# Performance work log

Hardware: AMD Instinct MI355X
Metric: run time of the kernel (lower is better)

The kernel has to match this reference:

```python
"""Hybrid decoder layer with parallel head groups (Hymba-style integration).

One pre-RMSNorm feeds a single combined input projection whose columns are
partitioned between two causal token mixers:
  A) gated DeltaNet (short causal conv on q/k/v, per-head decay, chunked WY form)
  B) LongNet-style dilated sliding-window attention with (window, dilation) pairs
     (128,1), (512,4), (2048,16), QK-norm and a T5 relative-position bias; the
     three dilation patterns are combined by their softmax denominators.
Each branch is widened Mamba-block style with a SiLU gate of its own width; the
branch outputs are concatenated over head groups and passed through one output
projection back into the residual stream.

Inputs : x (BATCH, SEQ, D_MODEL) float32 plus per-layer parameters (leading DEPTH
         axis) and one relative-bias table (ATT_HEADS, N_BUCKETS) shared by all layers.
Output : (BATCH, SEQ, D_MODEL)
"""
import math
import jax, jax.numpy as jnp
from jax import lax
import numpy as np

D_MODEL = 1024
BATCH = 8
SEQ = 4096
DEPTH = 1

D_DN = 512
DN_HEADS = 4
DN_HEAD_DIM = 128
CONV_WIDTH = 4
CHUNK = 64
D_ATT = 512
ATT_HEADS = 8
ATT_HEAD_DIM = 64
DILATED_PATTERNS = ((128, 1), (512, 4), (2048, 16))
N_BUCKETS = 32
MAX_DISTANCE = 2048
D_MIX = D_DN + D_ATT
D_IN = 4 * D_DN + 2 * DN_HEADS + 4 * D_ATT
EPS = 1e-6


def rms_norm(x, w):
    xf = x.astype(jnp.float32)
    return xf * lax.rsqrt(jnp.mean(xf * xf, axis=-1, keepdims=True) + EPS) * w.astype(jnp.float32)


def l2_norm(x):
    return x * lax.rsqrt(jnp.sum(x * x, axis=-1, keepdims=True) + EPS)


def split_heads(t, n_heads):
    b, s, _ = t.shape
    return t.reshape(b, s, n_heads, -1).transpose(0, 2, 1, 3)


def causal_depthwise_conv(u, w):
    """u: (B,S,C), w: (K,C); y_t = sum_i w[i] * u_{t-(K-1)+i}."""
    k_width = w.shape[0]
    s = u.shape[1]
    up = jnp.pad(u, ((0, 0), (k_width - 1, 0), (0, 0)))
    y = up[:, 0:s] * w[0]
    for i in range(1, k_width):
        y = y + up[:, i:i + s] * w[i]
    return y


def gated_delta_rule(q, k, v, g, beta):
    """Chunked gated delta rule.
    S_t = exp(g_t) (I - beta_t k_t k_t^T) S_{t-1} + beta_t k_t v_t^T,  o_t = S_t^T q_t.
    q,k: (B,H,S,dk) L2-normalised; v: (B,H,S,dv); g: (B,H,S) log decay; beta: (B,H,S).
    """
    b, h, s, dk = q.shape
    dv = v.shape[-1]
    n = s // CHUNK
    q = q * (dk ** -0.5)
    qc = q.reshape(b, h, n, CHUNK, dk)
    kc = k.reshape(b, h, n, CHUNK, dk)
    vc = v.reshape(b, h, n, CHUNK, dv)
    bc = beta.reshape(b, h, n, CHUNK)
    gc = jnp.cumsum(g.reshape(b, h, n, CHUNK), axis=-1)
    tril_incl = np.tril(np.ones((CHUNK, CHUNK), dtype=bool))
    tril_strict = np.tril(np.ones((CHUNK, CHUNK), dtype=bool), -1)
    diff = gc[..., :, None] - gc[..., None, :]
    decay = jnp.exp(jnp.where(tril_incl, diff, -jnp.inf))
    kb = kc * bc[..., None]
    a_mat = jnp.where(tril_strict, jnp.einsum('bhnid,bhnjd->bhnij', kb, kc) * decay, 0.0)
    l_mat = a_mat + jnp.eye(CHUNK, dtype=a_mat.dtype)
    u = lax.linalg.triangular_solve(l_mat, vc * bc[..., None], left_side=True, lower=True, unit_diagonal=True)
    w = lax.linalg.triangular_solve(l_mat, kb * jnp.exp(gc)[..., None], left_side=True, lower=True, unit_diagonal=True)
    attn_intra = jnp.einsum('bhnid,bhnjd->bhnij', qc, kc) * decay
    q_dec = qc * jnp.exp(gc)[..., None]
    k_tail = kc * jnp.exp(gc[..., -1:] - gc)[..., None]
    g_last = jnp.exp(gc[..., -1])
    xs = tuple(jnp.moveaxis(t, 2, 0) for t in (attn_intra, q_dec, k_tail, u, w, g_last))

    def step(state, inp):
        a_i, qd_i, kt_i, u_i, w_i, gl_i = inp
        v_new = u_i - jnp.einsum('bhck,bhkv->bhcv', w_i, state)
        o_i = jnp.einsum('bhck,bhkv->bhcv', qd_i, state) + jnp.einsum('bhij,bhjv->bhiv', a_i, v_new)
        state = state * gl_i[..., None, None] + jnp.einsum('bhck,bhcv->bhkv', kt_i, v_new)
        return state, o_i

    s0 = jnp.zeros((b, h, dk, dv), jnp.float32)
    _, o = lax.scan(step, s0, xs)
    return jnp.moveaxis(o, 0, 2).reshape(b, h, s, dv)


def t5_bucket(dist):
    """Causal T5 relative-position bucket for non-negative token distances (static numpy)."""
    max_exact = N_BUCKETS // 2
    d = np.maximum(dist, 1).astype(np.float64)
    large = max_exact + (np.log(d / max_exact) / math.log(MAX_DISTANCE / max_exact)
                         * (N_BUCKETS - max_exact)).astype(np.int32)
    large = np.minimum(large, N_BUCKETS - 1)
    return np.where(dist < max_exact, dist, large).astype(np.int32)


def dilated_pattern(q, k, v, rel_bias, window, dilation):
    """Query t attends to keys t - j*dilation, j = 0..window/dilation (causal).
    Keys are gathered by stride: positions are split into `dilation` residue classes,
    within which the pattern is a contiguous band of window/dilation steps, swept in
    blocks of that size (current block + previous block).
    q,k,v: (B,H,S,hd). Returns out (B,H,S,hd) and log softmax denominator (B,H,S).
    """
    b, h, s, hd = q.shape
    r = dilation
    l_sub = s // r
    w_steps = window // r
    blk = w_steps
    n_blk = -(-l_sub // blk)
    l_pad = n_blk * blk

    def to_blocks(t):
        t = t.reshape(b, h, l_sub, r, hd).transpose(0, 1, 3, 2, 4)
        t = jnp.pad(t, ((0, 0), (0, 0), (0, 0), (0, l_pad - l_sub), (0, 0)))
        return t.reshape(b, h, r, n_blk, blk, hd)

    def with_prev(t):
        prev = jnp.pad(t, ((0, 0), (0, 0), (0, 0), (1, 0), (0, 0), (0, 0)))[:, :, :, :-1]
        return jnp.concatenate([prev, t], axis=4)

    qb = to_blocks(q)
    kw = with_prev(to_blocks(k))
    vw = with_prev(to_blocks(v))
    qi = np.arange(blk)[:, None]
    kj = np.arange(2 * blk)[None, :]
    step = qi - kj + blk
    band = (step >= 0) & (step <= w_steps)
    key_idx = np.arange(n_blk)[:, None, None] * blk + kj[None] - blk
    mask = band[None] & (key_idx >= 0)
    buckets = t5_bucket(np.clip(step, 0, None) * r)
    bias = rel_bias.astype(jnp.float32)[:, buckets]
    scores = jnp.einsum('bhrnqd,bhrnkd->bhrnqk', qb, kw).astype(jnp.float32) + bias[:, None, None]
    scores = jnp.where(mask, scores, -jnp.inf)
    lse = jax.nn.logsumexp(scores, axis=-1)
    p = jnp.exp(scores - lse[..., None])
    o = jnp.einsum('bhrnqk,bhrnkd->bhrnqd', p, vw.astype(jnp.float32))
    o = o.reshape(b, h, r, l_pad, hd)[:, :, :, :l_sub].transpose(0, 1, 3, 2, 4).reshape(b, h, s, hd)
    lse = lse.reshape(b, h, r, l_pad)[:, :, :, :l_sub].transpose(0, 1, 3, 2).reshape(b, h, s)
    return o, lse


def deltanet_branch(qkv, z, b_proj, a_proj, conv_w, a_log, dt_bias, dn_norm_w):
    bsz, s, _ = qkv.shape
    qkv = jax.nn.silu(causal_depthwise_conv(qkv.astype(jnp.float32), conv_w.astype(jnp.float32)))
    q, k, v = jnp.split(qkv, 3, axis=-1)
    q = l2_norm(split_heads(q, DN_HEADS))
    k = l2_norm(split_heads(k, DN_HEADS))
    v = split_heads(v, DN_HEADS)
    beta = jax.nn.sigmoid(b_proj.astype(jnp.float32)).transpose(0, 2, 1)
    g = -jnp.exp(a_log.astype(jnp.float32)) * jax.nn.softplus(a_proj.astype(jnp.float32) + dt_bias.astype(jnp.float32))
    g = g.transpose(0, 2, 1)
    o = gated_delta_rule(q, k, v, g, beta)
    o = rms_norm(o, dn_norm_w).transpose(0, 2, 1, 3).reshape(bsz, s, D_DN)
    return o * jax.nn.silu(z.astype(jnp.float32))


def dilated_attention_branch(qkv, gate, q_norm_w, k_norm_w, rel_bias):
    bsz, s, _ = qkv.shape
    q, k, v = jnp.split(qkv, 3, axis=-1)
    q = rms_norm(split_heads(q, ATT_HEADS), q_norm_w) * (ATT_HEAD_DIM ** -0.5)
    k = rms_norm(split_heads(k, ATT_HEADS), k_norm_w)
    v = split_heads(v, ATT_HEADS).astype(jnp.float32)
    outs, lses = [], []
    for window, dilation in DILATED_PATTERNS:
        o_p, lse_p = dilated_pattern(q, k, v, rel_bias, window, dilation)
        outs.append(o_p)
        lses.append(lse_p)
    wts = jax.nn.softmax(jnp.stack(lses), axis=0)
    o = jnp.sum(wts[..., None] * jnp.stack(outs), axis=0)
    o = o.transpose(0, 2, 1, 3).reshape(bsz, s, D_ATT)
    return o * jax.nn.silu(gate.astype(jnp.float32))


def hybrid_layer(x, norm_w, w_in, conv_w, a_log, dt_bias, dn_norm_w, q_norm_w, k_norm_w, rel_bias, w_out):
    h = rms_norm(x, norm_w).astype(x.dtype)
    proj = h @ w_in
    cuts = [3 * D_DN, 4 * D_DN, 4 * D_DN + DN_HEADS, 4 * D_DN + 2 * DN_HEADS,
            4 * D_DN + 2 * DN_HEADS + 3 * D_ATT]
    qkv_dn, z_dn, b_dn, a_dn, qkv_att, gate_att = jnp.split(proj, cuts, axis=-1)
    y_dn = deltanet_branch(qkv_dn, z_dn, b_dn, a_dn, conv_w, a_log, dt_bias, dn_norm_w)
    y_att = dilated_attention_branch(qkv_att, gate_att, q_norm_w, k_norm_w, rel_bias)
    mixed = jnp.concatenate([y_dn, y_att], axis=-1).astype(x.dtype)
    return x + mixed @ w_out


def setup_inputs(seed: int = 0) -> dict:
    key = jax.random.key(seed)
    ks = jax.random.split(key, 11)
    x = jax.random.normal(ks[0], (BATCH, SEQ, D_MODEL), jnp.float32)
    norm_w = 1.0 + 0.1 * jax.random.normal(ks[1], (DEPTH, D_MODEL), jnp.float32)
    w_in = jax.random.normal(ks[2], (DEPTH, D_MODEL, D_IN), jnp.float32) * (D_MODEL ** -0.5)
    conv_w = jax.random.normal(ks[3], (DEPTH, CONV_WIDTH, 3 * D_DN), jnp.float32) * (CONV_WIDTH ** -0.5)
    a_log = jnp.log(jax.random.uniform(ks[4], (DEPTH, DN_HEADS), jnp.float32, minval=1.0, maxval=16.0))
    dt = jnp.exp(jax.random.uniform(ks[5], (DEPTH, DN_HEADS), jnp.float32,
                                    minval=math.log(1e-3), maxval=math.log(1e-1)))
    dt_bias = dt + jnp.log(-jnp.expm1(-dt))
    dn_norm_w = 1.0 + 0.1 * jax.random.normal(ks[6], (DEPTH, DN_HEAD_DIM), jnp.float32)
    q_norm_w = 1.0 + 0.1 * jax.random.normal(ks[7], (DEPTH, ATT_HEAD_DIM), jnp.float32)
    k_norm_w = 1.0 + 0.1 * jax.random.normal(ks[8], (DEPTH, ATT_HEAD_DIM), jnp.float32)
    rel_bias = 0.5 * jax.random.normal(ks[9], (ATT_HEADS, N_BUCKETS), jnp.float32)
    w_out = jax.random.normal(ks[10], (DEPTH, D_MIX, D_MODEL), jnp.float32) * (D_MIX ** -0.5)
    return {"x": x, "norm_w": norm_w, "w_in": w_in, "conv_w": conv_w, "a_log": a_log,
            "dt_bias": dt_bias, "dn_norm_w": dn_norm_w, "q_norm_w": q_norm_w,
            "k_norm_w": k_norm_w, "rel_bias": rel_bias, "w_out": w_out}


def reference(x, norm_w, w_in, conv_w, a_log, dt_bias, dn_norm_w, q_norm_w, k_norm_w, rel_bias, w_out):
    for layer in range(DEPTH):
        x = hybrid_layer(x, norm_w[layer], w_in[layer], conv_w[layer], a_log[layer], dt_bias[layer],
                         dn_norm_w[layer], q_norm_w[layer], k_norm_w[layer], rel_bias, w_out[layer])
    return x
```

## Files before the change

### kernel.hip

```cpp
#include <hip/hip_runtime.h>
#include <hip/hip_cooperative_groups.h>
#include <cstdint>
#include <cstdio>
namespace cg = cooperative_groups;

typedef unsigned short bf16_t;
typedef short bf16x8 __attribute__((ext_vector_type(8)));
typedef float f32x4 __attribute__((ext_vector_type(4)));
typedef float f32x16 __attribute__((ext_vector_type(16)));
typedef unsigned u32x4_t __attribute__((ext_vector_type(4)));
typedef unsigned u32x2_t __attribute__((ext_vector_type(2)));
typedef __bf16 bf16x2_t __attribute__((ext_vector_type(2)));
typedef float f32x2_t __attribute__((ext_vector_type(2)));
#define LDSP __attribute__((address_space(3)))

constexpr int NB = 8, SEQ = 4096, DM = 1024, MROWS = NB * SEQ;
constexpr int DIN = 4104, NPK = 4096;
constexpr int ATH = 8;
constexpr float EPS = 1e-6f;
constexpr size_t MiB = (size_t)1 << 20;

constexpr size_t OFF_R0 = 0;
constexpr size_t OFF_XN = OFF_R0, OFF_DNQ = OFF_R0, OFF_DNK = OFF_R0 + 32 * MiB, OFF_MIXED = OFF_R0;
constexpr size_t OFF_WTIN = 64 * MiB;
constexpr size_t OFF_WTOUT = 72 * MiB;
constexpr size_t OFF_BETA = 74 * MiB;
constexpr size_t OFF_G = OFF_BETA + MiB / 2;
constexpr size_t OFF_GCUM = 75 * MiB;
constexpr size_t OFF_R3 = 76 * MiB;
constexpr size_t OFF_PROJDN = OFF_R3, OFF_ATTP = OFF_R3  , OFF_LSE = OFF_R3 + 96 * MiB  ;
constexpr size_t OFF_Z = 176 * MiB;
constexpr size_t OFF_AQ = 208 * MiB;
constexpr size_t OFF_AK = 240 * MiB;
constexpr size_t OFF_AV = 272 * MiB;
constexpr size_t OFF_GATE = 304 * MiB;
constexpr size_t OFF_KNT = 336 * MiB;
constexpr size_t OFF_VIMG = 368 * MiB;
constexpr size_t OFF_T = 400 * MiB;
constexpr size_t OFF_ATTN = 416 * MiB;
constexpr size_t OFF_ODN = 432 * MiB;
constexpr size_t WS_NEED = 464 * MiB;

__device__ __forceinline__ bf16_t f2bf(float f) { unsigned u = __float_as_uint(f); u += 0x7FFFu + ((u >> 16) & 1u); return (bf16_t)(u >> 16); }
__device__ __forceinline__ float bf2f(bf16_t b) { return __uint_as_float(((unsigned)b) << 16); }
__device__ __forceinline__ float wave_sum(float v) {
#pragma unroll
    for (int o = 32; o >= 1; o >>= 1) v += __shfl_xor(v, o);
    return v;
}
__device__ __forceinline__ float wave_max(float v) {
#pragma unroll
    for (int o = 32; o >= 1; o >>= 1) v = fmaxf(v, __shfl_xor(v, o));
    return v;
}
__device__ __forceinline__ float silu_f(float y) { return y / (1.0f + __expf(-y)); }
__device__ __forceinline__ unsigned pk_bf16(float lo, float hi) { f32x2_t v = {lo, hi}; return __builtin_bit_cast(unsigned, __builtin_convertvector(v, bf16x2_t)); }
__device__ __forceinline__ float bflo(unsigned u) { return __uint_as_float(u << 16); }
__device__ __forceinline__ float bfhi(unsigned u) { return __uint_as_float(u & 0xFFFF0000u); }
__host__ __device__ __forceinline__ int crow(int i, int hh) { return (i & 3) + 8 * (i >> 2) + 4 * hh; }
__host__ __device__ __forceinline__ int perm16(int x) { return (x & ~12) | ((x & 4) << 1) | ((x & 8) >> 1); }
#define MFMA32(a, b, c) __builtin_amdgcn_mfma_f32_32x32x16_bf16((a), (b), (c), 0, 0, 0)
// ... 321 lines not shown
        unsigned kpk[8][1]; bf16_t kb[8][2];
#pragma unroll
        for (int pp = 0; pp < 8; ++pp) {
            const float sq = wave_sum(y[0][pp][0] * y[0][pp][0] + y[0][pp][1] * y[0][pp][1]), sk = wave_sum(y[1][pp][0] * y[1][pp][0] + y[1][pp][1] * y[1][pp][1]);
            const float rq = rsqrtf(sq + EPS) * 0.08838834764831845f, rk = rsqrtf(sk + EPS);
            const size_t ro = ((size_t)unit * 64 + 8 * w + pp) * 128 + dcol;
            *(unsigned*)(qn + ro) = pk_bf16(y[0][pp][0] * rq, y[0][pp][1] * rq);
            const unsigned kk = pk_bf16(y[1][pp][0] * rk, y[1][pp][1] * rk);
            *(unsigned*)(kn + ro) = kk; kpk[pp][0] = kk; kb[pp][0] = (bf16_t)(kk & 0xFFFFu); kb[pp][1] = (bf16_t)(kk >> 16);
        }
#pragma unroll
        for (int e = 0; e < 2; ++e)
#pragma unroll
            for (int hs = 0; hs < 2; ++hs) {
                u32x2_t v; v.x = (unsigned)kb[4 * hs][e] | ((unsigned)kb[4 * hs + 1][e] << 16); v.y = (unsigned)kb[4 * hs + 2][e] | ((unsigned)kb[4 * hs + 3][e] << 16);
                *(u32x2_t*)(knT + ((size_t)unit * 128 + d + e) * 64 + 16 * (w >> 1) + 8 * hs + 4 * (w & 1)) = v;
            }
#pragma unroll
        for (int e = 0; e < 2; ++e)
#pragma unroll
            for (int hs = 0; hs < 2; ++hs) {
                u32x2_t v; v.x = pk_bf16(y[2][4 * hs][e], y[2][4 * hs + 1][e]); v.y = pk_bf16(y[2][4 * hs + 2][e], y[2][4 * hs + 3][e]);
                *(u32x2_t*)(vimg + vimg_index(unit, 8 * w + 4 * hs, d + e)) = v;
            }
        if (w == 0) {
            float v = gdec[(size_t)bh * SEQ + t0 + lane];
#pragma unroll
            for (int o = 1; o < 64; o <<= 1) { const float t = __shfl_up(v, o); if (lane >= o) v += t; }
            gcum[(size_t)unit * 64 + lane] = v;
        }
    }
}

constexpr int D1B_LDS_PER_WAVE = 64 * 68 * 4 + 512;
__device__ void phase_dn_chunk(const Params& p, unsigned char* smem) {
    const bf16_t* qn = (const bf16_t*)(p.ws + OFF_DNQ); const bf16_t* kn = (const bf16_t*)(p.ws + OFF_DNK);
    const float* beta = (const float*)(p.ws + OFF_BETA); const float* gcum = (const float*)(p.ws + OFF_GCUM);
    bf16_t* Tm = (bf16_t*)(p.ws + OFF_T); bf16_t* attn = (bf16_t*)(p.ws + OFF_ATTN);
    const int tid0 = opaque_tid(), w = tid0 >> 6, lane = tid0 & 63, r = lane & 31, hh = lane >> 5;
    LDSP float* At = (LDSP float*)((LDSP unsigned char*)smem + w * D1B_LDS_PER_WAVE); LDSP float* tg = At + 64 * 68; LDSP float* tb = tg + 64;
    for (int c = blockIdx.x * 8 + w; c < NB * 4 * 64; c += gridDim.x * 8) {
        const int bh = c >> 6, n = c & 63;
        tg[lane] = gcum[(size_t)c * 64 + lane]; tb[lane] = beta[(size_t)bh * SEQ + n * 64 + lane];
        const bf16_t* kp = kn + ((size_t)c * 64 + r) * 128 + 8 * hh; const bf16_t* qp = qn + ((size_t)c * 64 + r) * 128 + 8 * hh;
#define D1B_TILE_A(rt, ct) do { f32x16 tile; _Pragma("unroll") for (int i = 0; i < 16; ++i) tile[i] = 0.f; \
        _Pragma("unroll 2") for (int s = 0; s < 8; ++s) { const bf16x8 ka = *(const bf16x8*)(kp + (rt) * 32 * 128 + 16 * s), kb2 = *(const bf16x8*)(kp + (ct) * 32 * 128 + 16 * s); tile = MFMA32(ka, kb2, tile); } \
        const int cc = 32 * (ct) + r; const float gcc = tg[cc]; \
        _Pragma("unroll") for (int g4 = 0; g4 < 4; ++g4) { const int j0 = 32 * (rt) + 8 * g4 + 4 * hh; const f32x4 gj = *(const LDSP f32x4*)(tg + j0), bj = *(const LDSP f32x4*)(tb + j0); f32x4 o; \
            _Pragma("unroll") for (int e = 0; e < 4; ++e) o[e] = bj[e] * __expf(fminf(gj[e] - gcc, 0.f)) * tile[4 * g4 + e]; \
            *(LDSP f32x4*)(At + cc * 68 + j0) = o; } \
        asm volatile("" ::: "memory"); } while (0)
        D1B_TILE_A(0, 0); D1B_TILE_A(1, 0); D1B_TILE_A(1, 1);
#undef D1B_TILE_A
        float Tr[64];
        int lane_o = lane; asm volatile("" : "+v"(lane_o));
#pragma unroll
        for (int cc = 63; cc >= 0; --cc) {
            float a0 = (lane_o == cc) ? 1.f : 0.f, a1 = 0.f;
#pragma unroll
            for (int j4 = ((cc + 1) & ~3); j4 < 64; j4 += 4) { const f32x4 av = *(const LDSP f32x4*)(At + cc * 68 + j4);
                if (j4 + 0 > cc) a0 -= Tr[j4 + 0] * av[0];
                if (j4 + 1 > cc) a1 -= Tr[j4 + 1] * av[1];
                if (j4 + 2 > cc) a0 -= Tr[j4 + 2] * av[2];
                if (j4 + 3 > cc) a1 -= Tr[j4 + 3] * av[3]; }
            Tr[cc] = a0 + a1;
        }
#pragma unroll
        for (int q = 0; q < 4; ++q)
#pragma unroll
            for (int half = 0; half < 2; ++half) { u32x4_t o;
                const int s0 = 8 * half;
                o.x = pk_bf16(Tr[16 * q + perm16(s0 + 0)], Tr[16 * q + perm16(s0 + 0) + 1]); o.y = pk_bf16(Tr[16 * q + perm16(s0 + 2)], Tr[16 * q + perm16(s0 + 2) + 1]);
                o.z = pk_bf16(Tr[16 * q + perm16(s0 + 4)], Tr[16 * q + perm16(s0 + 4) + 1]); o.w = pk_bf16(Tr[16 * q + perm16(s0 + 6)], Tr[16 * q + perm16(s0 + 6) + 1]);
                *(u32x4_t*)(Tm + ((size_t)c * 64 + lane) * 64 + 16 * q + s0) = o; }
#define D1B_TILE_ATT(jt, it) do { f32x16 tile; _Pragma("unroll") for (int i = 0; i < 16; ++i) tile[i] = 0.f; \
        _Pragma("unroll 2") for (int s = 0; s < 8; ++s) { const bf16x8 ka = *(const bf16x8*)(kp + (jt) * 32 * 128 + 16 * s), qb2 = *(const bf16x8*)(qp + (it) * 32 * 128 + 16 * s); tile = MFMA32(ka, qb2, tile); } \
        const int qi = 32 * (it) + r; const float gi = tg[qi]; \
        _Pragma("unroll") for (int s2 = 0; s2 < 2; ++s2) { float v[8]; \
            _Pragma("unroll") for (int a = 0; a < 2; ++a) { const int j0 = 32 * (jt) + 16 * s2 + 8 * a + 4 * hh; const f32x4 gj = *(const LDSP f32x4*)(tg + j0); \
                _Pragma("unroll") for (int e = 0; e < 4; ++e) v[4 * a + e] = (qi >= j0 + e) ? __expf(fminf(gi - gj[e], 0.f)) * tile[8 * s2 + 4 * a + e] : 0.f; } \
            u32x4_t o; o.x = pk_bf16(v[0], v[1]); o.y = pk_bf16(v[2], v[3]); o.z = pk_bf16(v[4], v[5]); o.w = pk_bf16(v[6], v[7]); \
            *(u32x4_t*)(attn + ((size_t)c * 64 + qi) * 64 + 32 * (jt) + 16 * s2 + 8 * hh) = o; } \
        asm volatile("" ::: "memory"); } while (0)
        D1B_TILE_ATT(0, 0); D1B_TILE_ATT(0, 1); D1B_TILE_ATT(1, 1);
#undef D1B_TILE_ATT
    }
}

constexpr int SCAN_BUF = 65536, SCAN_TBL = 2 * SCAN_BUF;
__device__ __forceinline__ int swz256(int row, int ch) { return (row * 16 + (ch ^ (row & 15))) * 16; }
__device__ __forceinline__ int swz128(int row, int ch) { const int sr = row >> 1; return (sr * 16 + ((((row & 1) << 3) | ch) ^ (sr & 7))) * 16; }
__device__ void phase_dn_scan(const Params& p, unsigned char* smem, int bh) {
    const unsigned char* qnb = p.ws + OFF_DNQ; const unsigned char* knb = p.ws + OFF_DNK; const unsigned char* kntb = p.ws + OFF_KNT;
    const unsigned char* tb_ = p.ws + OFF_T; const unsigned char* atb = p.ws + OFF_ATTN;
    const bf16_t* vimg = (const bf16_t*)(p.ws + OFF_VIMG); bf16_t* oimg = (bf16_t*)(p.ws + OFF_ODN);
    const float* beta = (const float*)(p.ws + OFF_BETA); const float* gcum = (const float*)(p.ws + OFF_GCUM);
    const int tid = opaque_tid(), lane = tid & 63, w = __builtin_amdgcn_readfirstlane(tid >> 6), r = lane & 31, hh = lane >> 5;
    LDSP unsigned char* lds = (LDSP unsigned char*)smem;
    auto stage = [&](int n, int bsel) {
        const size_t chunk = (size_t)bh * 64 + n;
        int ln = lane; asm volatile("" : "+v"(ln)); ln &= 63;
#pragma unroll
        for (int i = 0; i < 8; ++i) {
            const int k = w * 8 + i; const unsigned char* src;
            if (k < 32) { const int sl = (k & 15) * 64 + ln, row = sl >> 4, ch = (sl & 15) ^ (row & 15); src = (k < 16 ? knb : qnb) + chunk * 16384 + row * 256 + ch * 16; }
            else { const int sl = (k < 48 ? (k - 32) : (k < 56 ? (k - 48) : (k - 56))) * 64 + ln, sr = sl >> 4, lp = (sl & 15) ^ (sr & 7), row = sr * 2 + (lp >> 3), ch = lp & 7;
                   src = (k < 48 ? kntb + chunk * 16384 : (k < 56 ? tb_ + chunk * 8192 : atb + chunk * 8192)) + row * 128 + ch * 16; }
            __builtin_amdgcn_global_load_lds((const unsigned*)src, (LDSP unsigned*)(lds + bsel * SCAN_BUF + k * 1024), 16, 0, 0);
        }
        if (w == 7) { LDSP float* tbl = (LDSP float*)(lds + SCAN_TBL + bsel * 512); tbl[ln] = gcum[chunk * 64 + ln]; tbl[64 + ln] = beta[(size_t)bh * SEQ + n * 64 + ln]; }
    };
    f32x16 S[4];
#pragma unroll
    for (int dt = 0; dt < 4; ++dt)
#pragma unroll
        for (int i = 0; i < 16; ++i) S[dt][i] = 0.f;
#define SCAN_SB(kc) __builtin_bit_cast(bf16x8, (u32x4_t){pk_bf16(S[(kc) >> 1][8 * ((kc) & 1)], S[(kc) >> 1][8 * ((kc) & 1) + 1]), pk_bf16(S[(kc) >> 1][8 * ((kc) & 1) + 2], S[(kc) >> 1][8 * ((kc) & 1) + 3]), \
                                                     pk_bf16(S[(kc) >> 1][8 * ((kc) & 1) + 4], S[(kc) >> 1][8 * ((kc) & 1) + 5]), pk_bf16(S[(kc) >> 1][8 * ((kc) & 1) + 6], S[(kc) >> 1][8 * ((kc) & 1) + 7])})
    u32x4_t vr[2][2];
    if (w < 4) {
#pragma unroll
        for (int pt = 0; pt < 2; ++pt)
#pragma unroll
            for (int g = 0; g < 2; ++g) vr[pt][g] = *(const u32x4_t*)(vimg + (((((size_t)bh * 64 * 4 + w) * 2 + pt) * 2 + g) * 64 + lane) * 8);
    }
    stage(0, 0);
    asm volatile("s_waitcnt vmcnt(0)" ::: "memory");
    __syncthreads();
// ... 44 lines not shown
            for (int pt = 0; pt < 2; ++pt) {
                unsigned np[8], sp[8];
#pragma unroll
                for (int g4 = 0; g4 < 4; ++g4) { const int j0 = 32 * pt + 8 * g4 + 4 * hh; const f32x4 gj = *(const LDSP f32x4*)(tg + j0);
                    float et[4];
#pragma unroll
                    for (int e = 0; e < 4; ++e) et[e] = __expf(gl_last - gj[e]);
                    np[2 * g4] = pk_bf16(Vn[pt][4 * g4], Vn[pt][4 * g4 + 1]); np[2 * g4 + 1] = pk_bf16(Vn[pt][4 * g4 + 2], Vn[pt][4 * g4 + 3]);
                    sp[2 * g4] = pk_bf16(Vn[pt][4 * g4] * et[0], Vn[pt][4 * g4 + 1] * et[1]); sp[2 * g4 + 1] = pk_bf16(Vn[pt][4 * g4 + 2] * et[2], Vn[pt][4 * g4 + 3] * et[3]); }
#pragma unroll
                for (int s = 0; s < 2; ++s) { u32x4_t a4, b4; a4.x = np[4 * s]; a4.y = np[4 * s + 1]; a4.z = np[4 * s + 2]; a4.w = np[4 * s + 3]; b4.x = sp[4 * s]; b4.y = sp[4 * s + 1]; b4.z = sp[4 * s + 2]; b4.w = sp[4 * s + 3];
                    Vnb[pt][s] = __builtin_bit_cast(bf16x8, a4); Vsb[pt][s] = __builtin_bit_cast(bf16x8, b4); }
            }
            asm volatile("" ::: "memory");
            f32x16 O[2];
#pragma unroll
            for (int i = 0; i < 16; ++i) { O[0][i] = 0.f; O[1][i] = 0.f; }
#pragma unroll
            for (int kc = 0; kc < 8; ++kc) {
                const bf16x8 a0 = *(const LDSP bf16x8*)(Bqn + swz256(r, 2 * kc + hh)), a1 = *(const LDSP bf16x8*)(Bqn + swz256(32 + r, 2 * kc + hh));
                const bf16x8 sb = SCAN_SB(kc); O[0] = MFMA32(a0, sb, O[0]); O[1] = MFMA32(a1, sb, O[1]);
            }
#pragma unroll
            for (int pt = 0; pt < 2; ++pt)
#pragma unroll
                for (int g4 = 0; g4 < 4; ++g4) { const int j0 = 32 * pt + 8 * g4 + 4 * hh; const f32x4 gj = *(const LDSP f32x4*)(tg + j0);
#pragma unroll
                    for (int e = 0; e < 4; ++e) O[pt][4 * g4 + e] *= __expf(gj[e]); }
#pragma unroll
            for (int kc = 0; kc < 4; ++kc) {
                if (kc < 2) { const bf16x8 a0 = *(const LDSP bf16x8*)(Bat + swz128(r, 2 * kc + hh)); O[0] = MFMA32(a0, Vnb[kc >> 1][kc & 1], O[0]); }
                const bf16x8 a1 = *(const LDSP bf16x8*)(Bat + swz128(32 + r, 2 * kc + hh)); O[1] = MFMA32(a1, Vnb[kc >> 1][kc & 1], O[1]);
            }
#pragma unroll
            for (int pt = 0; pt < 2; ++pt)
#pragma unroll
                for (int g = 0; g < 2; ++g) { u32x4_t o; o.x = pk_bf16(O[pt][8 * g], O[pt][8 * g + 1]); o.y = pk_bf16(O[pt][8 * g + 2], O[pt][8 * g + 3]); o.z = pk_bf16(O[pt][8 * g + 4], O[pt][8 * g + 5]); o.w = pk_bf16(O[pt][8 * g + 6], O[pt][8 * g + 7]);
                    *(u32x4_t*)(oimg + (((((size_t)chunk * 4 + w) * 2 + pt) * 2 + g) * 64 + lane) * 8) = o; }
            if (n + 1 < 64) {
#pragma unroll
                for (int pt = 0; pt < 2; ++pt)
#pragma unroll
                    for (int g = 0; g < 2; ++g) vr[pt][g] = *(const u32x4_t*)(vimg + ((((((size_t)chunk + 1) * 4 + w) * 2 + pt) * 2 + g) * 64 + lane) * 8);
            }
            asm volatile("" ::: "memory");
            const float glf = __expf(gl_last);
#pragma unroll
            for (int dt = 0; dt < 4; ++dt) {
#pragma unroll
                for (int i = 0; i < 16; ++i) S[dt][i] *= glf;
#pragma unroll
                for (int kc = 0; kc < 4; ++kc) { const bf16x8 a = *(const LDSP bf16x8*)(BknT + swz128(32 * dt + r, 2 * kc + hh)); S[dt] = MFMA32(a, Vsb[kc >> 1][kc & 1], S[dt]); }
            }
        }
        asm volatile("s_waitcnt vmcnt(0)" ::: "memory");
        __syncthreads();
    }
}

__device__ void phase_mix(const Params& p) {
    const bf16_t* odn = (const bf16_t*)(p.ws + OFF_ODN); const bf16_t* zs = (const bf16_t*)(p.ws + OFF_Z); const bf16_t* gate = (const bf16_t*)(p.ws + OFF_GATE);
    const bf16_t* attp = (const bf16_t*)(p.ws + OFF_ATTP); const float* lse = (const float*)(p.ws + OFF_LSE);
    bf16_t* mixed = (bf16_t*)(p.ws + OFF_MIXED);
    const int tid = opaque_tid(), lane = tid & 63, wpb = blockDim.x >> 6, gw = blockIdx.x * wpb + (tid >> 6), nw = gridDim.x * wpb;
    for (int item = gw; item < MROWS * 12; item += nw) {
        const int row = item / 12, j = item % 12, b = row / SEQ, t = row % SEQ;
        if (j < 4) {
            const int h = j, chunk = (b * 4 + h) * 64 + (t >> 6);
            const float v0 = bf2f(odn[vimg_index(chunk, t & 63, lane)]), v1 = bf2f(odn[vimg_index(chunk, t & 63, 64 + lane)]);
            const float rstd = rsqrtf(wave_sum(v0 * v0 + v1 * v1) * (1.0f / 128.f) + EPS);
            const float z0 = bf2f(zs[(size_t)row * 512 + h * 128 + lane]), z1 = bf2f(zs[(size_t)row * 512 + h * 128 + 64 + lane]);
            mixed[(size_t)row * DM + h * 128 + lane] = f2bf(v0 * rstd * p.dn_norm_w[lane] * z0);
            mixed[(size_t)row * DM + h * 128 + 64 + lane] = f2bf(v1 * rstd * p.dn_norm_w[64 + lane] * z1);
        } else {
            const int h = j - 4; const size_t q = (size_t)(b * 8 + h) * SEQ + t, PS = (size_t)MROWS * 8;
            const float l0 = lse[q], l1 = lse[PS + q], l2 = lse[2 * PS + q], mx = fmaxf(l0, fmaxf(l1, l2));
            const float w0 = __expf(l0 - mx), w1 = __expf(l1 - mx), w2 = __expf(l2 - mx);
            const float o = (w0 * bf2f(attp[q * 64 + lane]) + w1 * bf2f(attp[(PS + q) * 64 + lane]) + w2 * bf2f(attp[(2 * PS + q) * 64 + lane])) / (w0 + w1 + w2);
            mixed[(size_t)row * DM + 512 + h * 64 + lane] = f2bf(o * bf2f(gate[(size_t)row * 512 + h * 64 + lane]));
        }
    }
}

__device__ __forceinline__ int t5_bucket_dev(int d) {
    if (d < 16) return d;
    int bkt = 16;
    const int bnd[15] = {22, 30, 40, 54, 73, 99, 134, 182, 246, 332, 450, 609, 825, 1117, 1513};
#pragma unroll
    for (int i = 0; i < 15; ++i) bkt += (d >= bnd[i]) ? 1 : 0;
    return bkt;
}
constexpr int ATT_UNITS = NB * 8 * 48, ATT_VBYTES = 384 * 128, ATT_TAB = ATT_VBYTES + 1024;
typedef short s16x4_t __attribute__((ext_vector_type(4)));
__device__ void phase_attn(const Params& p, unsigned char* smem, int vb, int vg) {
    const bf16_t* aq = (const bf16_t*)(p.ws + OFF_AQ); const bf16_t* ak = (const bf16_t*)(p.ws + OFF_AK); const unsigned char* avb = p.ws + OFF_AV;
    const int tid = opaque_tid(), w = __builtin_amdgcn_readfirstlane(tid >> 6);
    LDSP unsigned char* lds = (LDSP unsigned char*)smem; LDSP float* btab = (LDSP float*)(lds + ATT_TAB);
    for (int unit = vb; unit < ATT_UNITS; unit += vg) {
        int lane = tid; asm volatile("" : "+v"(lane)); lane &= 63;
        const int r = lane & 31, hh = lane >> 5, blk16 = (lane >> 4) & 1, q4 = (lane & 15) >> 2, pp = lane & 3;
        const int bh = unit / 48, u = unit % 48, pat = u >> 4, v = u & 15, h = bh & 7;
        const int rd = pat == 0 ? 1 : (pat == 1 ? 4 : 16), res = pat == 0 ? 0 : (pat == 1 ? (v >> 2) : v), M0 = (pat == 0 ? v : (pat == 1 ? (v & 3) : 0)) * 256;
        const size_t hb = (size_t)bh * SEQ;
        __syncthreads();
        if (tid < 129) btab[tid] = p.rel_bias[h * 32 + t5_bucket_dev(tid * rd)];
#pragma unroll
        for (int i = 0; i < 6; ++i) {
            const int k = w * 6 + i, sl = k * 64 + lane, row = sl >> 3, ch = (sl & 7) ^ (((row >> 1) & 1) << 2);
            int mk = M0 - 128 + row; mk = mk < 0 ? 0 : mk;
            __builtin_amdgcn_global_load_lds((const unsigned*)(avb + (hb + (size_t)(mk * rd + res)) * 128 + ch * 16), (LDSP unsigned*)(lds + k * 1024), 16, 0, 0);
        }
        const int mq = M0 + 32 * w + r; const size_t tq = hb + (size_t)(mq * rd + res);
// ... 34 lines not shown
#pragma unroll
            for (int i = 0; i < 16; ++i) { const float e = __expf(Sc[kt][i] - mx); Sc[kt][i] = e; lsum += e; }
        lsum += __shfl_xor(lsum, 32);
        f32x16 O[2];
#pragma unroll
        for (int i = 0; i < 16; ++i) { O[0][i] = 0.f; O[1][i] = 0.f; }
        const int xb = (q4 >> 1) & 1;
        LDSP unsigned char* vl0 = lds + (32 * w + 4 * hh + q4) * 128 + ((2 * blk16 + (pp >> 1)) + 4 * xb) * 16 + 8 * (pp & 1);
        LDSP unsigned char* vl1 = lds + (32 * w + 4 * hh + q4) * 128 + ((2 * blk16 + (pp >> 1)) + 4 * (xb ^ 1)) * 16 + 8 * (pp & 1);
#pragma unroll
        for (int kt = 0; kt < 5; ++kt)
#pragma unroll
            for (int s2 = 0; s2 < 2; ++s2) {
                asm volatile("" ::: "memory");
                u32x4_t pk; pk.x = pk_bf16(Sc[kt][8 * s2], Sc[kt][8 * s2 + 1]); pk.y = pk_bf16(Sc[kt][8 * s2 + 2], Sc[kt][8 * s2 + 3]); pk.z = pk_bf16(Sc[kt][8 * s2 + 4], Sc[kt][8 * s2 + 5]); pk.w = pk_bf16(Sc[kt][8 * s2 + 6], Sc[kt][8 * s2 + 7]);
                const bf16x8 pb = __builtin_bit_cast(bf16x8, pk);
                const int ro = (32 * kt + 16 * s2) * 128;
                const s16x4_t a0l = __builtin_amdgcn_ds_read_tr16_b64_v4i16((LDSP s16x4_t*)(vl0 + ro)), a0h = __builtin_amdgcn_ds_read_tr16_b64_v4i16((LDSP s16x4_t*)(vl0 + ro + 8 * 128));
                const s16x4_t a1l = __builtin_amdgcn_ds_read_tr16_b64_v4i16((LDSP s16x4_t*)(vl1 + ro)), a1h = __builtin_amdgcn_ds_read_tr16_b64_v4i16((LDSP s16x4_t*)(vl1 + ro + 8 * 128));
                O[0] = MFMA32(__builtin_shufflevector(a0l, a0h, 0, 1, 2, 3, 4, 5, 6, 7), pb, O[0]);
                O[1] = MFMA32(__builtin_shufflevector(a1l, a1h, 0, 1, 2, 3, 4, 5, 6, 7), pb, O[1]);
            }
        const float inv = 1.0f / lsum;
        bf16_t* op = (bf16_t*)(p.ws + OFF_ATTP) + ((size_t)pat * MROWS * 8 + tq) * 64;
#pragma unroll
        for (int dt = 0; dt < 2; ++dt)
#pragma unroll
            for (int g4 = 0; g4 < 4; ++g4) { u32x2_t o; o.x = pk_bf16(O[dt][4 * g4] * inv, O[dt][4 * g4 + 1] * inv); o.y = pk_bf16(O[dt][4 * g4 + 2] * inv, O[dt][4 * g4 + 3] * inv);
                *(u32x2_t*)(op + 32 * dt + 8 * g4 + 4 * hh) = o; }
        if (hh == 0) ((float*)(p.ws + OFF_LSE))[(size_t)pat * MROWS * 8 + tq] = mx + __logf(lsum);
    }
}

constexpr int NTHREADS = 512;
constexpr size_t DYN_LDS = 147456;
constexpr int SCAN_BLOCKS = 32;
__global__ void __launch_bounds__(NTHREADS, 2) fwd_mega(Params p) {
    cg::grid_group grid = cg::this_grid();
    extern __shared__ __attribute__((aligned(16))) unsigned char smem[];
    float* smf = (float*)smem;
    phase_weights(p);
    phase_norm(p, smf);
    grid.sync();
    { pg8::Gemm g{(const bf16_t*)(p.ws + OFF_XN), (const bf16_t*)(p.ws + OFF_WTIN), MROWS, NPK, DM}; pg8::StaticOrder S; S.init(MROWS, NPK, (int)gridDim.x, (int)blockIdx.x);
      EpiProjSplit E{p.ws, p.q_norm_w, p.k_norm_w};
      pg8::gemm_phase<EpiProjSplit, pg8::StaticOrder, true, true>((PG8_LAS unsigned char*)smem, g, S, E); }
    grid.sync();
    phase_dn_prep(p);
    grid.sync();
    phase_dn_chunk(p, smem);
    grid.sync();
    if ((int)blockIdx.x < SCAN_BLOCKS) phase_dn_scan(p, smem, blockIdx.x);
    else phase_attn(p, smem, blockIdx.x - SCAN_BLOCKS, gridDim.x - SCAN_BLOCKS);
    grid.sync();
    phase_mix(p);
    grid.sync();
    { pg8::Gemm g{(const bf16_t*)(p.ws + OFF_MIXED), (const bf16_t*)(p.ws + OFF_WTOUT), MROWS, DM, DM}; pg8::StaticOrder S; S.init(MROWS, DM, (int)gridDim.x, (int)blockIdx.x);
      EpiOutRes E{p.x, p.out}; pg8::gemm_phase<EpiOutRes, pg8::StaticOrder, true, true>((PG8_LAS unsigned char*)smem, g, S, E); }
}

extern "C" void kernel_launch(void* const* d_in, const int* in_sizes, int n_in, void* d_out, int out_size, void* d_ws, size_t ws_size, hipStream_t stream) {
    (void)in_sizes; (void)n_in; (void)out_size;
    if (ws_size < WS_NEED) { fprintf(stderr, "workspace too small: %zu < %zu\n", ws_size, (size_t)WS_NEED); return; }
    static int grid_blocks = 0;
    if (!grid_blocks) {
        int dev = 0, cus = 0, per_cu = 0;
        (void)hipGetDevice(&dev);
        (void)hipDeviceGetAttribute(&cus, hipDeviceAttributeMultiprocessorCount, dev);
        (void)hipFuncSetAttribute((const void*)fwd_mega, hipFuncAttributeMaxDynamicSharedMemorySize, (int)DYN_LDS);
        (void)hipOccupancyMaxActiveBlocksPerMultiprocessor(&per_cu, fwd_mega, NTHREADS, DYN_LDS);
        if (per_cu > 1) per_cu = 1;
        grid_blocks = cus * per_cu;
        if (grid_blocks <= SCAN_BLOCKS) fprintf(stderr, "grid too small: %d\n", grid_blocks);
    }
    Params p{};
    p.x = (const float*)d_in[0]; p.norm_w = (const float*)d_in[1]; p.w_in = (const float*)d_in[2]; p.conv_w = (const float*)d_in[3]; p.a_log = (const float*)d_in[4];
    p.dt_bias = (const float*)d_in[5]; p.dn_norm_w = (const float*)d_in[6]; p.q_norm_w = (const float*)d_in[7]; p.k_norm_w = (const float*)d_in[8]; p.rel_bias = (const float*)d_in[9];
    p.w_out = (const float*)d_in[10]; p.out = (float*)d_out; p.ws = (unsigned char*)d_ws;
    void* args[] = {&p};
    hipError_t e = hipLaunchCooperativeKernel((const void*)fwd_mega, dim3(grid_blocks), dim3(NTHREADS), args, DYN_LDS, stream);
    if (e != hipSuccess) fprintf(stderr, "cooperative launch failed: %s (grid %d)\n", hipGetErrorString(e), grid_blocks);
}
```

Before: 1.169 ms.

## Replace grid.sync with hierarchical XCD barrier and vectorize DN chunk/mix phases

Swaps cooperative-groups grid syncs for a custom two-level barrier that first counts arrivals per XCD and then across XCDs through workspace atomics, which a memset resets before each launch. It also keeps the 64x64 A-matrix in MFMA registers and reads it with readlane during the triangular solve instead of staging it in LDS. The DeltaNet output is now written row-major, so the mix phase can use vectorized 8-wide loads with shuffle reductions. The custom barrier carries risk through its spin timeouts and memory ordering, and the scan now writes its output as scattered 2-byte stores.

After: 963.6 us. 1.21x faster.

```diff
diff --git a/kernel.hip b/kernel.hip
--- a/kernel.hip
+++ b/kernel.hip
@@ -27,6 +27,7 @@
 constexpr size_t OFF_BETA = 74 * MiB;
 constexpr size_t OFF_G = OFF_BETA + MiB / 2;
 constexpr size_t OFF_GCUM = 75 * MiB;
+constexpr size_t OFF_BAR = 75 * MiB + MiB / 2;
 constexpr size_t OFF_R3 = 76 * MiB;
 constexpr size_t OFF_PROJDN = OFF_R3, OFF_ATTP = OFF_R3  , OFF_LSE = OFF_R3 + 96 * MiB  ;
 constexpr size_t OFF_Z = 176 * MiB;
@@ -414,37 +415,38 @@
     }
 }
 
-constexpr int D1B_LDS_PER_WAVE = 64 * 68 * 4 + 512;
+constexpr int D1B_LDS_PER_WAVE = 512;
 __device__ void phase_dn_chunk(const Params& p, unsigned char* smem) {
     const bf16_t* qn = (const bf16_t*)(p.ws + OFF_DNQ); const bf16_t* kn = (const bf16_t*)(p.ws + OFF_DNK);
     const float* beta = (const float*)(p.ws + OFF_BETA); const float* gcum = (const float*)(p.ws + OFF_GCUM);
     bf16_t* Tm = (bf16_t*)(p.ws + OFF_T); bf16_t* attn = (bf16_t*)(p.ws + OFF_ATTN);
     const int tid0 = opaque_tid(), w = tid0 >> 6, lane = tid0 & 63, r = lane & 31, hh = lane >> 5;
-    LDSP float* At = (LDSP float*)((LDSP unsigned char*)smem + w * D1B_LDS_PER_WAVE); LDSP float* tg = At + 64 * 68; LDSP float* tb = tg + 64;
+    LDSP float* tg = (LDSP float*)((LDSP unsigned char*)smem + w * D1B_LDS_PER_WAVE); LDSP float* tb = tg + 64;
     for (int c = blockIdx.x * 8 + w; c < NB * 4 * 64; c += gridDim.x * 8) {
         const int bh = c >> 6, n = c & 63;
         tg[lane] = gcum[(size_t)c * 64 + lane]; tb[lane] = beta[(size_t)bh * SEQ + n * 64 + lane];
         const bf16_t* kp = kn + ((size_t)c * 64 + r) * 128 + 8 * hh; const bf16_t* qp = qn + ((size_t)c * 64 + r) * 128 + 8 * hh;
-#define D1B_TILE_A(rt, ct) do { f32x16 tile; _Pragma("unroll") for (int i = 0; i < 16; ++i) tile[i] = 0.f; \
+        f32x16 A00, A10, A11;
+#define D1B_TILE_A(tile, rt, ct) do { _Pragma("unroll") for (int i = 0; i < 16; ++i) tile[i] = 0.f; \
         _Pragma("unroll 2") for (int s = 0; s < 8; ++s) { const bf16x8 ka = *(const bf16x8*)(kp + (rt) * 32 * 128 + 16 * s), kb2 = *(const bf16x8*)(kp + (ct) * 32 * 128 + 16 * s); tile = MFMA32(ka, kb2, tile); } \
-        const int cc = 32 * (ct) + r; const float gcc = tg[cc]; \
-        _Pragma("unroll") for (int g4 = 0; g4 < 4; ++g4) { const int j0 = 32 * (rt) + 8 * g4 + 4 * hh; const f32x4 gj = *(const LDSP f32x4*)(tg + j0), bj = *(const LDSP f32x4*)(tb + j0); f32x4 o; \
-            _Pragma("unroll") for (int e = 0; e < 4; ++e) o[e] = bj[e] * __expf(fminf(gj[e] - gcc, 0.f)) * tile[4 * g4 + e]; \
-            *(LDSP f32x4*)(At + cc * 68 + j0) = o; } \
-        asm volatile("" ::: "memory"); } while (0)
-        D1B_TILE_A(0, 0); D1B_TILE_A(1, 0); D1B_TILE_A(1, 1);
+        const float gcc = tg[32 * (ct) + r]; \
+        _Pragma("unroll") for (int g4 = 0; g4 < 4; ++g4) { const int j0 = 32 * (rt) + 8 * g4 + 4 * hh; const f32x4 gj = *(const LDSP f32x4*)(tg + j0), bj = *(const LDSP f32x4*)(tb + j0); \
+            _Pragma("unroll") for (int e = 0; e < 4; ++e) tile[4 * g4 + e] *= bj[e] * __expf(fminf(gj[e] - gcc, 0.f)); } } while (0)
+        D1B_TILE_A(A00, 0, 0); D1B_TILE_A(A10, 1, 0); D1B_TILE_A(A11, 1, 1);
 #undef D1B_TILE_A
         float Tr[64];
         int lane_o = lane; asm volatile("" : "+v"(lane_o));
 #pragma unroll
         for (int cc = 63; cc >= 0; --cc) {
             float a0 = (lane_o == cc) ? 1.f : 0.f, a1 = 0.f;
-#pragma unroll
-            for (int j4 = ((cc + 1) & ~3); j4 < 64; j4 += 4) { const f32x4 av = *(const LDSP f32x4*)(At + cc * 68 + j4);
-                if (j4 + 0 > cc) a0 -= Tr[j4 + 0] * av[0];
-                if (j4 + 1 > cc) a1 -= Tr[j4 + 1] * av[1];
-                if (j4 + 2 > cc) a0 -= Tr[j4 + 2] * av[2];
-                if (j4 + 3 > cc) a1 -= Tr[j4 + 3] * av[3]; }
+            int z = 0;
+            if (cc < 63) asm volatile("" : "+s"(z) : "v"(Tr[cc + 1]));
+#pragma unroll
+            for (int j = cc + 1; j < 64; ++j) {
+                const int rt = j >> 5, ct = cc >> 5, i = 4 * ((j & 31) >> 3) + (j & 3), src = (cc & 31) + 32 * ((j >> 2) & 1);
+                const float av = __int_as_float(__builtin_amdgcn_readlane(__float_as_int(rt == 0 ? A00[i] : (ct == 0 ? A10[i] : A11[i])), src + z));
+                if (j & 1) a1 -= Tr[j] * av; else a0 -= Tr[j] * av;
+            }
             Tr[cc] = a0 + a1;
         }
 #pragma unroll
@@ -475,7 +477,7 @@
 __device__ void phase_dn_scan(const Params& p, unsigned char* smem, int bh) {
     const unsigned char* qnb = p.ws + OFF_DNQ; const unsigned char* knb = p.ws + OFF_DNK; const unsigned char* kntb = p.ws + OFF_KNT;
     const unsigned char* tb_ = p.ws + OFF_T; const unsigned char* atb = p.ws + OFF_ATTN;
-    const bf16_t* vimg = (const bf16_t*)(p.ws + OFF_VIMG); bf16_t* oimg = (bf16_t*)(p.ws + OFF_ODN);
+    const bf16_t* vimg = (const bf16_t*)(p.ws + OFF_VIMG); bf16_t* orm = (bf16_t*)(p.ws + OFF_ODN);
     const float* beta = (const float*)(p.ws + OFF_BETA); const float* gcum = (const float*)(p.ws + OFF_GCUM);
     const int tid = opaque_tid(), lane = tid & 63, w = __builtin_amdgcn_readfirstlane(tid >> 6), r = lane & 31, hh = lane >> 5;
     LDSP unsigned char* lds = (LDSP unsigned char*)smem;
@@ -586,11 +588,13 @@
                 if (kc < 2) { const bf16x8 a0 = *(const LDSP bf16x8*)(Bat + swz128(r, 2 * kc + hh)); O[0] = MFMA32(a0, Vnb[kc >> 1][kc & 1], O[0]); }
                 const bf16x8 a1 = *(const LDSP bf16x8*)(Bat + swz128(32 + r, 2 * kc + hh)); O[1] = MFMA32(a1, Vnb[kc >> 1][kc & 1], O[1]);
             }
-#pragma unroll
-            for (int pt = 0; pt < 2; ++pt)
-#pragma unroll
-                for (int g = 0; g < 2; ++g) { u32x4_t o; o.x = pk_bf16(O[pt][8 * g], O[pt][8 * g + 1]); o.y = pk_bf16(O[pt][8 * g + 2], O[pt][8 * g + 3]); o.z = pk_bf16(O[pt][8 * g + 4], O[pt][8 * g + 5]); o.w = pk_bf16(O[pt][8 * g + 6], O[pt][8 * g + 7]);
-                    *(u32x4_t*)(oimg + (((((size_t)chunk * 4 + w) * 2 + pt) * 2 + g) * 64 + lane) * 8) = o; }
+            {
+                bf16_t* orow = orm + ((size_t)bh * SEQ + n * 64 + 4 * hh) * 128 + 32 * w + r;
+#pragma unroll
+                for (int pt = 0; pt < 2; ++pt)
+#pragma unroll
+                    for (int i = 0; i < 16; ++i) orow[(size_t)(32 * pt + 8 * (i >> 2) + (i & 3)) * 128] = (bf16_t)(pk_bf16(O[pt][i], 0.f) & 0xFFFFu);
+            }
             if (n + 1 < 64) {
 #pragma unroll
                 for (int pt = 0; pt < 2; ++pt)
@@ -612,26 +616,41 @@
     }
 }
 
+__device__ __forceinline__ void unpack8(const u32x4_t v, float (&f)[8]) { f[0] = bflo(v.x); f[1] = bfhi(v.x); f[2] = bflo(v.y); f[3] = bfhi(v.y); f[4] = bflo(v.z); f[5] = bfhi(v.z); f[6] = bflo(v.w); f[7] = bfhi(v.w); }
 __device__ void phase_mix(const Params& p) {
     const bf16_t* odn = (const bf16_t*)(p.ws + OFF_ODN); const bf16_t* zs = (const bf16_t*)(p.ws + OFF_Z); const bf16_t* gate = (const bf16_t*)(p.ws + OFF_GATE);
     const bf16_t* attp = (const bf16_t*)(p.ws + OFF_ATTP); const float* lse = (const float*)(p.ws + OFF_LSE);
     bf16_t* mixed = (bf16_t*)(p.ws + OFF_MIXED);
     const int tid = opaque_tid(), lane = tid & 63, wpb = blockDim.x >> 6, gw = blockIdx.x * wpb + (tid >> 6), nw = gridDim.x * wpb;
-    for (int item = gw; item < MROWS * 12; item += nw) {
-        const int row = item / 12, j = item % 12, b = row / SEQ, t = row % SEQ;
-        if (j < 4) {
-            const int h = j, chunk = (b * 4 + h) * 64 + (t >> 6);
-            const float v0 = bf2f(odn[vimg_index(chunk, t & 63, lane)]), v1 = bf2f(odn[vimg_index(chunk, t & 63, 64 + lane)]);
-            const float rstd = rsqrtf(wave_sum(v0 * v0 + v1 * v1) * (1.0f / 128.f) + EPS);
-            const float z0 = bf2f(zs[(size_t)row * 512 + h * 128 + lane]), z1 = bf2f(zs[(size_t)row * 512 + h * 128 + 64 + lane]);
-            mixed[(size_t)row * DM + h * 128 + lane] = f2bf(v0 * rstd * p.dn_norm_w[lane] * z0);
-            mixed[(size_t)row * DM + h * 128 + 64 + lane] = f2bf(v1 * rstd * p.dn_norm_w[64 + lane] * z1);
+    for (int item = gw; item < 2 * MROWS; item += nw) {
+        if (item < MROWS) {
+            const int row = item, b = row >> 12, t = row & 4095, h = lane >> 4, d8 = (lane & 15) * 8;
+            float o[8], z[8];
+            unpack8(*(const u32x4_t*)(odn + ((size_t)(b * 4 + h) * SEQ + t) * 128 + d8), o);
+            unpack8(*(const u32x4_t*)(zs + (size_t)row * 512 + h * 128 + d8), z);
+            float ss = 0.f;
+#pragma unroll
+            for (int e = 0; e < 8; ++e) ss += o[e] * o[e];
+            ss += __shfl_xor(ss, 1); ss += __shfl_xor(ss, 2); ss += __shfl_xor(ss, 4); ss += __shfl_xor(ss, 8);
+            const float rstd = rsqrtf(ss * (1.0f / 128.f) + EPS);
+            const f32x4 w0 = *(const f32x4*)(p.dn_norm_w + d8), w1 = *(const f32x4*)(p.dn_norm_w + d8 + 4);
+            u32x4_t r4;
+            r4.x = pk_bf16(o[0] * rstd * w0[0] * z[0], o[1] * rstd * w0[1] * z[1]); r4.y = pk_bf16(o[2] * rstd * w0[2] * z[2], o[3] * rstd * w0[3] * z[3]);
+            r4.z = pk_bf16(o[4] * rstd * w1[0] * z[4], o[5] * rstd * w1[1] * z[5]); r4.w = pk_bf16(o[6] * rstd * w1[2] * z[6], o[7] * rstd * w1[3] * z[7]);
+            *(u32x4_t*)(mixed + (size_t)row * DM + h * 128 + d8) = r4;
         } else {
-            const int h = j - 4; const size_t q = (size_t)(b * 8 + h) * SEQ + t, PS = (size_t)MROWS * 8;
+            const int g = item - MROWS, bh = g >> 9, t = (g & 511) * 8 + (lane >> 3), d8 = (lane & 7) * 8, b = bh >> 3, h = bh & 7;
+            const size_t q = (size_t)bh * SEQ + t, PS = (size_t)MROWS * 8, row = (size_t)b * SEQ + t;
             const float l0 = lse[q], l1 = lse[PS + q], l2 = lse[2 * PS + q], mx = fmaxf(l0, fmaxf(l1, l2));
-            const float w0 = __expf(l0 - mx), w1 = __expf(l1 - mx), w2 = __expf(l2 - mx);
-            const float o = (w0 * bf2f(attp[q * 64 + lane]) + w1 * bf2f(attp[(PS + q) * 64 + lane]) + w2 * bf2f(attp[(2 * PS + q) * 64 + lane])) / (w0 + w1 + w2);
-            mixed[(size_t)row * DM + 512 + h * 64 + lane] = f2bf(o * bf2f(gate[(size_t)row * 512 + h * 64 + lane]));
+            float w0 = __expf(l0 - mx), w1 = __expf(l1 - mx), w2 = __expf(l2 - mx); const float inv = 1.0f / (w0 + w1 + w2); w0 *= inv; w1 *= inv; w2 *= inv;
+            float a0[8], a1[8], a2[8], gt[8];
+            unpack8(*(const u32x4_t*)(attp + q * 64 + d8), a0); unpack8(*(const u32x4_t*)(attp + (PS + q) * 64 + d8), a1); unpack8(*(const u32x4_t*)(attp + (2 * PS + q) * 64 + d8), a2);
+            unpack8(*(const u32x4_t*)(gate + row * 512 + h * 64 + d8), gt);
+            float o[8];
+#pragma unroll
+            for (int e = 0; e < 8; ++e) o[e] = (w0 * a0[e] + w1 * a1[e] + w2 * a2[e]) * gt[e];
+            u32x4_t r4; r4.x = pk_bf16(o[0], o[1]); r4.y = pk_bf16(o[2], o[3]); r4.z = pk_bf16(o[4], o[5]); r4.w = pk_bf16(o[6], o[7]);
+            *(u32x4_t*)(mixed + row * DM + 512 + h * 64 + d8) = r4;
         }
     }
 }
@@ -732,6 +751,75 @@
     }
 }
 
+#define XB_TMO      128
+#define XB_XCNT(j)  (256  + 64 * (j))
+#define XB_XSUB(j)  (1280 + 64 * (j))
+#define XB_XGEN(j)  (2304 + 64 * (j))
+#define XB_TOP      3328
+#define XB_TOPGEN   3392
+#define XCD_BAR_WORDS 3456
+#define XB_SPIN_CAP (1u << 18)
+#define LAS __attribute__((address_space(3)))
+
+__device__ __forceinline__ unsigned xb_ld(unsigned* p)              { return __hip_atomic_load(p, __ATOMIC_RELAXED, __HIP_MEMORY_SCOPE_AGENT); }
+__device__ __forceinline__ unsigned xb_add(unsigned* p, unsigned v) { return __hip_atomic_fetch_add(p, v, __ATOMIC_RELAXED, __HIP_MEMORY_SCOPE_AGENT); }
+__device__ __forceinline__ unsigned xb_xcc_id() { return (unsigned)__builtin_amdgcn_s_getreg((3 << 11) | 20) & 0xFu; }
+#define XB_SPIN(cond, bar) do { unsigned _sp = 0; while (cond) { __builtin_amdgcn_s_sleep(1); \
+    if ((++_sp & 255u) == 0u) { if (xb_ld(&(bar)[XB_TMO])) break; if (_sp > XB_SPIN_CAP) { atomicAdd(&(bar)[XB_TMO], 1u); break; } } } } while (0)
+
+struct XcdBarrier {
+    unsigned* bar; unsigned x;
+    volatile LAS unsigned* st;
+};
+
+__device__ __forceinline__ XcdBarrier xcd_barrier_post(unsigned* bar, volatile LAS unsigned* st) {
+    XcdBarrier b; b.bar = bar; b.x = xb_xcc_id(); b.st = st;
+    if (threadIdx.x == 0) (void)xb_add(&bar[XB_XCNT(b.x)], 1u);
+    return b;
+}
+__device__ __forceinline__ void xcd_barrier_complete(unsigned* bar, unsigned x, unsigned& nloc, unsigned& nx) {
+    const unsigned G = gridDim.x * gridDim.y * gridDim.z;
+    unsigned sum, cnt, mine, sp = 0u;
+    for (;;) {
+        sum = 0u; cnt = 0u; mine = 0u;
+#pragma unroll
+        for (unsigned j = 0; j < 16; ++j) { const unsigned c = xb_ld(&bar[XB_XCNT(j)]); sum += c; cnt += (c > 0u) ? 1u : 0u; mine = (j == x) ? c : mine; }
+        if (sum == G) break;
+        __builtin_amdgcn_s_sleep(1);
+        if ((++sp & 255u) == 0u) { if (xb_ld(&bar[XB_TMO])) break; if (sp > XB_SPIN_CAP) { atomicAdd(&bar[XB_TMO], 1u); break; } }
+    }
+    nloc = mine > 0u ? mine : 1u; nx = cnt > 0u ? cnt : 1u;
+}
+
+__device__ __forceinline__ void xcd_barrier(const XcdBarrier& b) {
+    asm volatile("s_waitcnt vmcnt(0)" ::: "memory");
+    __syncthreads();
+    if (threadIdx.x == 0) {
+        unsigned* bar = b.bar;
+        __builtin_amdgcn_s_waitcnt(0);
+        unsigned nloc = b.st[0], nx = b.st[1];
+        if (nloc == 0u) { xcd_barrier_complete(bar, b.x, nloc, nx); b.st[0] = nloc; b.st[1] = nx; }
+        const unsigned old = xb_add(&bar[XB_XSUB(b.x)], 1u);
+        const unsigned gen = old / nloc;
+        if (old + 1u == (gen + 1u) * nloc) {
+            __builtin_amdgcn_fence(__ATOMIC_RELEASE, "agent");
+            asm volatile("s_waitcnt vmcnt(0)" ::: "memory");
+            const unsigned og = xb_add(&bar[XB_TOP], 1u);
+            const unsigned tg = og / nx;
+            if (og + 1u == (tg + 1u) * nx) xb_add(&bar[XB_TOPGEN], 1u);
+            else XB_SPIN(xb_ld(&bar[XB_TOPGEN]) == tg, bar);
+            __builtin_amdgcn_fence(__ATOMIC_ACQUIRE, "agent");
+            xb_add(&bar[XB_XGEN(b.x)], 1u);
+            asm volatile("s_waitcnt vmcnt(0)" ::: "memory");
+        } else {
+            XB_SPIN(xb_ld(&bar[XB_XGEN(b.x)]) == gen, bar);
+            __builtin_amdgcn_fence(__ATOMIC_ACQUIRE, "agent");
+            asm volatile("s_waitcnt vmcnt(0)" ::: "memory");
+        }
+    }
+    __syncthreads();
+}
+
 constexpr int NTHREADS = 512;
 constexpr size_t DYN_LDS = 147456;
 constexpr int SCAN_BLOCKS = 32;
@@ -739,24 +827,29 @@
     cg::grid_group grid = cg::this_grid();
     extern __shared__ __attribute__((aligned(16))) unsigned char smem[];
     float* smf = (float*)smem;
-    phase_weights(p);
-    phase_norm(p, smf);
-    grid.sync();
-    { pg8::Gemm g{(const bf16_t*)(p.ws + OFF_XN), (const bf16_t*)(p.ws + OFF_WTIN), MROWS, NPK, DM}; pg8::StaticOrder S; S.init(MROWS, NPK, (int)gridDim.x, (int)blockIdx.x);
+    volatile LAS unsigned* xbst = (volatile LAS unsigned*)((LAS unsigned char*)smem + DYN_LDS - 16);
+    if (threadIdx.x < 4) xbst[threadIdx.x] = 0u;
+    __syncthreads();
+    const XcdBarrier xbar = xcd_barrier_post((unsigned*)(p.ws + OFF_BAR), xbst);
+    if (p.ws == nullptr) grid.sync();
+#define GRID_SYNC() xcd_barrier(xbar)
+#ifndef PROBE_DUP
+#define PROBE_DUP 0
+#endif
+#define DUP(k) for (int rep_ = 0; rep_ < ((PROBE_DUP == (k)) ? 2 : 1); ++rep_)
+    DUP(1) { phase_weights(p); phase_norm(p, smf); GRID_SYNC(); }
+    DUP(2) { pg8::Gemm g{(const bf16_t*)(p.ws + OFF_XN), (const bf16_t*)(p.ws + OFF_WTIN), MROWS, NPK, DM}; pg8::StaticOrder S; S.init(MROWS, NPK, (int)gridDim.x, (int)blockIdx.x);
       EpiProjSplit E{p.ws, p.q_norm_w, p.k_norm_w};
-      pg8::gemm_phase<EpiProjSplit, pg8::StaticOrder, true, true>((PG8_LAS unsigned char*)smem, g, S, E); }
-    grid.sync();
-    phase_dn_prep(p);
-    grid.sync();
-    phase_dn_chunk(p, smem);
-    grid.sync();
-    if ((int)blockIdx.x < SCAN_BLOCKS) phase_dn_scan(p, smem, blockIdx.x);
-    else phase_attn(p, smem, blockIdx.x - SCAN_BLOCKS, gridDim.x - SCAN_BLOCKS);
-    grid.sync();
-    phase_mix(p);
-    grid.sync();
-    { pg8::Gemm g{(const bf16_t*)(p.ws + OFF_MIXED), (const bf16_t*)(p.ws + OFF_WTOUT), MROWS, DM, DM}; pg8::StaticOrder S; S.init(MROWS, DM, (int)gridDim.x, (int)blockIdx.x);
-      EpiOutRes E{p.x, p.out}; pg8::gemm_phase<EpiOutRes, pg8::StaticOrder, true, true>((PG8_LAS unsigned char*)smem, g, S, E); }
+      pg8::gemm_phase<EpiProjSplit, pg8::StaticOrder, true, true>((PG8_LAS unsigned char*)smem, g, S, E); GRID_SYNC(); }
+    DUP(3) { phase_dn_prep(p); GRID_SYNC(); }
+    DUP(4) { phase_dn_chunk(p, smem); GRID_SYNC(); }
+    DUP(5) { if ((int)blockIdx.x < SCAN_BLOCKS) phase_dn_scan(p, smem, blockIdx.x);
+      else phase_attn(p, smem, blockIdx.x - SCAN_BLOCKS, gridDim.x - SCAN_BLOCKS);
+      GRID_SYNC(); }
+    DUP(6) { phase_mix(p); GRID_SYNC(); }
+    DUP(7) { pg8::Gemm g{(const bf16_t*)(p.ws + OFF_MIXED), (const bf16_t*)(p.ws + OFF_WTOUT), MROWS, DM, DM}; pg8::StaticOrder S; S.init(MROWS, DM, (int)gridDim.x, (int)blockIdx.x);
+      EpiOutRes E{p.x, p.out}; pg8::gemm_phase<EpiOutRes, pg8::StaticOrder, true, true>((PG8_LAS unsigned char*)smem, g, S, E); if (rep_ == 0 && PROBE_DUP == 7) GRID_SYNC(); }
+    if (PROBE_DUP == 8) { GRID_SYNC(); GRID_SYNC(); GRID_SYNC(); GRID_SYNC(); }
 }
 
 extern "C" void kernel_launch(void* const* d_in, const int* in_sizes, int n_in, void* d_out, int out_size, void* d_ws, size_t ws_size, hipStream_t stream) {
@@ -777,6 +870,7 @@
     p.x = (const float*)d_in[0]; p.norm_w = (const float*)d_in[1]; p.w_in = (const float*)d_in[2]; p.conv_w = (const float*)d_in[3]; p.a_log = (const float*)d_in[4];
     p.dt_bias = (const float*)d_in[5]; p.dn_norm_w = (const float*)d_in[6]; p.q_norm_w = (const float*)d_in[7]; p.k_norm_w = (const float*)d_in[8]; p.rel_bias = (const float*)d_in[9];
     p.w_out = (const float*)d_in[10]; p.out = (float*)d_out; p.ws = (unsigned char*)d_ws;
+    (void)hipMemsetAsync((unsigned char*)d_ws + OFF_BAR, 0, XCD_BAR_WORDS * 4, stream);
     void* args[] = {&p};
     hipError_t e = hipLaunchCooperativeKernel((const void*)fwd_mega, dim3(grid_blocks), dim3(NTHREADS), args, DYN_LDS, stream);
     if (e != hipSuccess) fprintf(stderr, "cooperative launch failed: %s (grid %d)\n", hipGetErrorString(e), grid_blocks);
```
